# Optimization experiments

Hardware: AMD Instinct MI355X
Metric: run time of the kernel (lower is better)

The kernel has to match this reference:

```python
"""Two-layer bidirectional hybrid encoder trunk (interleaved token mixers + PEER channel mixer).

Layer i uses token mixer (i mod 2): mixer 0 = short gated convolution (LFM2 style),
mixer 1 = windowed grouped-query attention (+-128 tokens) with per-head sink logit and a
shared T5 relative-position bias. Every layer is followed by a product-key expert
retrieval channel mixer (PEER). Pre-RMSNorm, plain residual adds, final RMSNorm.

Input  x: (BATCH, SEQ, D_MODEL) float32
Output  : (BATCH, SEQ, D_MODEL)
"""
import math
import jax, jax.numpy as jnp
from jax import lax

D_MODEL = 1024
BATCH = 2
SEQ = 8192
DEPTH = 2

N_MIXERS = 2
N_CONV_LAYERS = (DEPTH + N_MIXERS - 1) // N_MIXERS
N_ATTN_LAYERS = DEPTH // N_MIXERS
CONV_WIDTH = 3
N_HEADS = 16
N_KV_HEADS = 4
HEAD_DIM = D_MODEL // N_HEADS
GROUP = N_HEADS // N_KV_HEADS
WINDOW = 128
BLOCK = 128
NEG_INF = -1e30
N_BUCKETS = 32
MAX_DISTANCE = 128
PEER_HEADS = 8
N_KEYS = 128
N_EXPERTS = N_KEYS * N_KEYS
PEER_TOPK = 16
QUERY_DIM = 256
SUB_DIM = QUERY_DIM // 2
PEER_CHUNK = 128
RMS_EPS = 1e-6


def _rmsnorm(x, g):
    xf = x.astype(jnp.float32)
    y = xf * lax.rsqrt(jnp.mean(xf * xf, axis=-1, keepdims=True) + RMS_EPS)
    return (y * g.astype(jnp.float32)).astype(x.dtype)


def _short_conv_mixer(x, w_in, w_conv, w_out):
    gate_b, gate_c, h = jnp.split(x @ w_in, 3, axis=-1)
    y = lax.conv_general_dilated(
        gate_c * h, w_conv[:, None, :].astype(h.dtype),
        window_strides=(1,), padding=((CONV_WIDTH // 2, CONV_WIDTH // 2),),
        dimension_numbers=("NWC", "WIO", "NWC"), feature_group_count=D_MODEL)
    return (gate_b * y) @ w_out


def _t5_bucket(rel):
    half = N_BUCKETS // 2
    max_exact = half // 2
    ret = jnp.where(rel > 0, half, 0)
    n = jnp.abs(rel)
    nf = jnp.maximum(n, 1).astype(jnp.float32)
    large = max_exact + (jnp.log(nf / max_exact) / math.log(MAX_DISTANCE / max_exact)
                         * (half - max_exact)).astype(jnp.int32)
    large = jnp.minimum(large, half - 1)
    return ret + jnp.where(n < max_exact, n, large)


def _windowed_gqa(x, w_qkv, sink, w_o, rel_bias):
    bsz, s, _ = x.shape
    nb = s // BLOCK
    qkv = x @ w_qkv
    q = qkv[..., :N_HEADS * HEAD_DIM].reshape(bsz, nb, BLOCK, N_KV_HEADS, GROUP, HEAD_DIM)
    k = qkv[..., N_HEADS * HEAD_DIM:(N_HEADS + N_KV_HEADS) * HEAD_DIM].reshape(bsz, s, N_KV_HEADS, HEAD_DIM)
    v = qkv[..., (N_HEADS + N_KV_HEADS) * HEAD_DIM:].reshape(bsz, s, N_KV_HEADS, HEAD_DIM)

    def band(t):
        tp = jnp.pad(t, ((0, 0), (BLOCK, BLOCK), (0, 0), (0, 0)))
        tb = tp.reshape(bsz, nb + 2, BLOCK, N_KV_HEADS, HEAD_DIM)
        return jnp.concatenate([tb[:, :-2], tb[:, 1:-1], tb[:, 2:]], axis=2)

    kw, vw = band(k), band(v)
    scores = jnp.einsum("bnqhgd,bnkhd->bnhgqk", q, kw).astype(jnp.float32) / math.sqrt(HEAD_DIM)

    qi = jnp.arange(BLOCK)[:, None]
    kj = jnp.arange(3 * BLOCK)[None, :]
    rel = kj - BLOCK - qi
    bias = rel_bias[_t5_bucket(rel)].astype(jnp.float32)
    bias = jnp.transpose(bias, (2, 0, 1)).reshape(N_KV_HEADS, GROUP, BLOCK, 3 * BLOCK)
    kpos = jnp.arange(nb)[:, None] * BLOCK - BLOCK + jnp.arange(3 * BLOCK)[None, :]
    valid = (jnp.abs(rel) <= WINDOW)[None] & ((kpos >= 0) & (kpos < s))[:, None, :]
    logits = jnp.where(valid[None, :, None, None], scores + bias, NEG_INF)

    sink_logit = jnp.broadcast_to(sink.astype(jnp.float32).reshape(N_KV_HEADS, GROUP, 1, 1),
                                  logits.shape[:-1] + (1,))
    probs = jax.nn.softmax(jnp.concatenate([logits, sink_logit], axis=-1), axis=-1)[..., :-1]
    out = jnp.einsum("bnhgqk,bnkhd->bnqhgd", probs.astype(vw.dtype), vw)
    return out.reshape(bsz, s, N_HEADS * HEAD_DIM) @ w_o


def _peer(xn, w_q, subkeys, u_tab, v_tab):
    bsz, s, d = xn.shape
    t = xn.reshape(-1, d)
    n_tok = t.shape[0]
    q = (t @ w_q).reshape(n_tok, PEER_HEADS, 2, SUB_DIM)
    sc = jnp.einsum("thpd,hpnd->thpn", q, subkeys).astype(jnp.float32)
    sv, si = lax.top_k(sc, PEER_TOPK)
    cand = (sv[:, :, 0, :, None] + sv[:, :, 1, None, :]).reshape(n_tok, PEER_HEADS, PEER_TOPK * PEER_TOPK)
    cidx = (si[:, :, 0, :, None] * N_KEYS + si[:, :, 1, None, :]).reshape(n_tok, PEER_HEADS, PEER_TOPK * PEER_TOPK)
    top_v, pos = lax.top_k(cand, PEER_TOPK)
    idx = jnp.take_along_axis(cidx, pos, axis=-1)
    g = jax.nn.softmax(top_v, axis=-1)

    n_chunks = n_tok // PEER_CHUNK
    n_sel = PEER_HEADS * PEER_TOPK

    def expert_block(args):
        xc, ic, gc = args
        u = jnp.take(u_tab, ic, axis=0)
        h = jnp.einsum("cd,ced->ce", xc, u)
        a = gc.astype(xc.dtype) * jax.nn.gelu(h, approximate=False)
        return jnp.einsum("ce,ced->cd", a, jnp.take(v_tab, ic, axis=0))

    out = lax.map(expert_block, (t.reshape(n_chunks, PEER_CHUNK, d),
                                 idx.reshape(n_chunks, PEER_CHUNK, n_sel),
                                 g.reshape(n_chunks, PEER_CHUNK, n_sel)))
    return out.reshape(bsz, s, d)


def setup_inputs(seed: int = 0) -> dict:
    key = jax.random.key(seed)
    ks = jax.random.split(key, 20)
    D = D_MODEL
    nrm = lambda k, shape, scale: jax.random.normal(k, shape, jnp.float32) * scale
    qkv_cols = (N_HEADS + 2 * N_KV_HEADS) * HEAD_DIM
    return {
        "x": nrm(ks[0], (BATCH, SEQ, D), 1.0),
        "conv_norm_g": 1.0 + nrm(ks[1], (N_CONV_LAYERS, D), 0.02),
        "conv_w_in": nrm(ks[2], (N_CONV_LAYERS, D, 3 * D), D ** -0.5),
        "conv_w": nrm(ks[3], (N_CONV_LAYERS, CONV_WIDTH, D), CONV_WIDTH ** -0.5),
        "conv_w_out": nrm(ks[4], (N_CONV_LAYERS, D, D), D ** -0.5),
        "attn_norm_g": 1.0 + nrm(ks[5], (N_ATTN_LAYERS, D), 0.02),
        "attn_w_qkv": nrm(ks[6], (N_ATTN_LAYERS, D, qkv_cols), D ** -0.5),
        "attn_sink": nrm(ks[7], (N_ATTN_LAYERS, N_HEADS), 0.5),
        "attn_w_o": nrm(ks[8], (N_ATTN_LAYERS, N_HEADS * HEAD_DIM, D), (N_HEADS * HEAD_DIM) ** -0.5),
        "rel_bias": nrm(ks[9], (N_BUCKETS, N_HEADS), 0.1),
        "ffn_norm_g": 1.0 + nrm(ks[10], (DEPTH, D), 0.02),
        "peer_w_q": nrm(ks[11], (DEPTH, D, PEER_HEADS * QUERY_DIM), D ** -0.5),
        "peer_subkeys": nrm(ks[12], (DEPTH, PEER_HEADS, 2, N_KEYS, SUB_DIM), SUB_DIM ** -0.5),
        "peer_u": nrm(ks[13], (DEPTH, N_EXPERTS, D), D ** -0.5),
        "peer_v": nrm(ks[14], (DEPTH, N_EXPERTS, D), D ** -0.5),
        "final_norm_g": 1.0 + nrm(ks[15], (D,), 0.02),
    }


def reference(x, conv_norm_g, conv_w_in, conv_w, conv_w_out, attn_norm_g, attn_w_qkv,
              attn_sink, attn_w_o, rel_bias, ffn_norm_g, peer_w_q, peer_subkeys,
              peer_u, peer_v, final_norm_g):
    for i in range(DEPTH):
        j = i // N_MIXERS
        if i % N_MIXERS == 0:
            x = x + _short_conv_mixer(_rmsnorm(x, conv_norm_g[j]), conv_w_in[j], conv_w[j], conv_w_out[j])
        else:
            x = x + _windowed_gqa(_rmsnorm(x, attn_norm_g[j]), attn_w_qkv[j], attn_sink[j],
                                  attn_w_o[j], rel_bias)
        x = x + _peer(_rmsnorm(x, ffn_norm_g[i]), peer_w_q[i], peer_subkeys[i], peer_u[i], peer_v[i])
    return _rmsnorm(x, final_norm_g)
```

## Files before the change

kernel.hip:

```cpp
#include <hip/hip_runtime.h>
#include <cstdio>
#include <cstdint>
namespace pg8 {
#define PG8_LAS __attribute__((address_space(3)))
typedef unsigned short bf16_t;
typedef short bf16x8 __attribute__((ext_vector_type(8)));
typedef float f32x4 __attribute__((ext_vector_type(4)));
typedef unsigned u32x4 __attribute__((ext_vector_type(4)));
constexpr int BM = 256, BK = 64, HALF = 128, HTB = HALF * BK * 2  , STAGE_BYTES = 8 * HTB, NXCD = 8, WGM = 8;

__host__ __device__ __forceinline__ int lds_byte(int r, int c) { const int st = (r >> 4) * 2 + (c >> 5), rr = r & 15, cc = c & 31, ob = rr * 64 + cc * 2; return st * 1024 + (ob ^ (((ob >> 9) & 1) << 5)); }
__host__ __device__ __forceinline__ void stage_rc(int b, int& R, int& C) { const int st = b / 1024, sb = b % 1024, swz = sb ^ (((sb >> 9) & 1) << 5); R = (st >> 1) * 16 + swz / 64; C = (st & 1) * 32 + (swz % 64) / 2; }
__host__ __device__ __forceinline__ int perm32(int rho) { const int n = rho >> 4, i = rho & 15; return 8 * (i >> 2) + 4 * n + (i & 3); }

struct Unit { int pm, pn; };
struct Gemm { const bf16_t* A; const bf16_t* Bt; int M, N, K; };

struct StaticOrder {
    int nM, nN, nwg, G, c;
    __host__ __device__ void init(int M, int N, int G_, int c_) { nM = M / BM; nN = N / BM; nwg = nM * nN; G = G_; c = c_; }
    __host__ __device__ bool next(int i, Unit& u) const {
        const long L = (long)i * G + c; if (L >= nwg) return false;
        int wgid = (int)L; { const int q = nwg / NXCD, r = nwg % NXCD, xcd = wgid % NXCD, off = wgid / NXCD; wgid = (xcd < r ? xcd * (q + 1) : r * (q + 1) + (xcd - r) * q) + off; }
        const int nig = WGM * nN, gid = wgid / nig, fm = gid * WGM, gsz = (nM - fm) < WGM ? (nM - fm) : WGM;
// ... 252 lines not shown
#pragma unroll
        for (unsigned j = 0; j < 16; ++j) { const unsigned c = xb_ld(&bar[XB_XCNT(j)]); sum += c; cnt += (c > 0u) ? 1u : 0u; mine = (j == x) ? c : mine; }
        if (sum == G) break;
        __builtin_amdgcn_s_sleep(1);
        if ((++sp & 255u) == 0u) { if (xb_ld(&bar[XB_TMO])) break; if (sp > XB_SPIN_CAP) { atomicAdd(&bar[XB_TMO], 1u); break; } }
    }
    nloc = mine > 0u ? mine : 1u; nx = cnt > 0u ? cnt : 1u;
}

__device__ __forceinline__ void xcd_barrier(const XcdBarrier& b) {
    asm volatile("s_waitcnt vmcnt(0)" ::: "memory");
    __syncthreads();
    if (threadIdx.x == 0) {
        unsigned* bar = b.bar;
        __builtin_amdgcn_s_waitcnt(0);
        unsigned nloc = b.st[0], nx = b.st[1];
        if (nloc == 0u) { xcd_barrier_complete(bar, b.x, nloc, nx); b.st[0] = nloc; b.st[1] = nx; }
        const unsigned old = xb_add(&bar[XB_XSUB(b.x)], 1u);
        const unsigned gen = old / nloc;
        if (old + 1u == (gen + 1u) * nloc) {
            __builtin_amdgcn_fence(__ATOMIC_RELEASE, "agent");
            asm volatile("s_waitcnt vmcnt(0)" ::: "memory");
            const unsigned og = xb_add(&bar[XB_TOP], 1u);
            const unsigned tg = og / nx;
            if (og + 1u == (tg + 1u) * nx) xb_add(&bar[XB_TOPGEN], 1u);
            else XB_SPIN(xb_ld(&bar[XB_TOPGEN]) == tg, bar);
            __builtin_amdgcn_fence(__ATOMIC_ACQUIRE, "agent");
            xb_add(&bar[XB_XGEN(b.x)], 1u);
            asm volatile("s_waitcnt vmcnt(0)" ::: "memory");
        } else {
            XB_SPIN(xb_ld(&bar[XB_XGEN(b.x)]) == gen, bar);
            __builtin_amdgcn_fence(__ATOMIC_ACQUIRE, "agent");
            asm volatile("s_waitcnt vmcnt(0)" ::: "memory");
        }
    }
    __syncthreads();
}

DI void p0_transpose_item(const float* W, int K, int N, bf16* WT, LAS float* scr, int item, int lane, const float* gain, int nscaled, float cscale) {
    const int nblk = N / 32, kb = item / nblk, nb = item % nblk, k0 = 64 * kb, n0 = 32 * nb;
    float tv[32];
#pragma unroll
    for (int i = 0; i < 32; ++i) tv[i] = W[(size_t)(k0 + 2 * i + (lane >> 5)) * N + n0 + (lane & 31)];
#pragma unroll
    for (int i = 0; i < 32; ++i) { const int kk = 2 * i + (lane >> 5); float v = tv[i]; if (gain) v *= gain[k0 + kk]; scr[kk * 33 + (lane & 31)] = v; }
    LDS_WAIT();
    const int c = lane & 7;
#pragma unroll
    for (int j = 0; j < 4; ++j) { const int n = (lane >> 3) + 8 * j; const LAS float* s = scr + (8 * c) * 33 + n; const float cs = (n0 + n < nscaled) ? cscale : 1.f;
        v4u o; o.x = pk2(s[0 * 33] * cs, s[1 * 33] * cs); o.y = pk2(s[2 * 33] * cs, s[3 * 33] * cs); o.z = pk2(s[4 * 33] * cs, s[5 * 33] * cs); o.w = pk2(s[6 * 33] * cs, s[7 * 33] * cs);
        *(v4u*)(WT + (size_t)(n0 + n) * K + k0 + 8 * c) = o; }
    LDS_WAIT();
}
struct P0Args { const float *x, *conv_g, *w_in, *w_out, *attn_g, *w_qkv, *w_o, *ffn_g, *w_pq, *subk, *pu, *pv;
                bf16 *WinT, *WoutT, *WqkvT, *WoT, *WpqT, *SKb; unsigned char *U8, *V8; bf16* XB; float* SS0; };
DI void p0_prologue(const P0Args& a, LAS unsigned char* lds, int vcu, int G, int wave, int lane, int tid) {
    LAS float* scr = (LAS float*)(lds + wave * 16384);
    const int gw = vcu * NWAVES + wave, NGW = G * NWAVES;
    constexpr int I_IN = 16 * (NIN / 32), I_OUT = 16 * (D / 32), I_QKV = 16 * (NQKV / 32), I_O = I_OUT;
    constexpr int NITEMS = I_IN + I_OUT + I_QKV + I_O;
    for (int it = gw; it < NITEMS; it += NGW) {
        int r = it;
        if (r < I_IN) { p0_transpose_item(a.w_in, D, NIN, a.WinT, scr, r, lane, a.conv_g, 0, 1.f); continue; } r -= I_IN;
        if (r < I_OUT) { p0_transpose_item(a.w_out, D, D, a.WoutT, scr, r, lane, nullptr, 0, 1.f); continue; } r -= I_OUT;
        if (r < I_QKV) { p0_transpose_item(a.w_qkv, D, NQKV, a.WqkvT, scr, r, lane, a.attn_g, 1024, QSCALE); continue; } r -= I_QKV;
        p0_transpose_item(a.w_o, D, D, a.WoT, scr, r, lane, nullptr, 0, 1.f);
    }
    { const int fr = lane & 15, fq = lane >> 4;
      for (int task = gw; task < 2 * 16 * 8 * 16; task += NGW) { const int kc = task & 15, nt = (task >> 4) & 7, hp = (task >> 7) & 15, l = task >> 11;
        const float* skp = a.subk + ((size_t)(l * 16 + hp) * 128 + nt * 16 + fr) * 128 + fq * 8;
        bf16x8 bfr[4];
#pragma unroll
        for (int ks = 0; ks < 4; ++ks) { const f32x4 v0 = *(const f32x4*)(skp + ks * 32), v1 = *(const f32x4*)(skp + ks * 32 + 4);
            v4u w; w.x = pk2(v0[0], v0[1]); w.y = pk2(v0[2], v0[3]); w.z = pk2(v1[0], v1[1]); w.w = pk2(v1[2], v1[3]); bfr[ks] = __builtin_bit_cast(bf16x8, w); }
#pragma unroll 1
        for (int kt = 0; kt < 4; ++kt) { const int k0 = kc * 64 + kt * 16;
            const float* wp = a.w_pq + ((size_t)l * D + k0 + fr) * NPQ + hp * 128 + fq * 8;
            f32x4 acc = {0.f, 0.f, 0.f, 0.f};
#pragma unroll
            for (int ks = 0; ks < 4; ++ks) { const f32x4 v0 = *(const f32x4*)(wp + ks * 32), v1 = *(const f32x4*)(wp + ks * 32 + 4);
                v4u w; w.x = pk2(v0[0], v0[1]); w.y = pk2(v0[2], v0[3]); w.z = pk2(v1[0], v1[1]); w.w = pk2(v1[2], v1[3]);
                acc = __builtin_amdgcn_mfma_f32_16x16x32_bf16(__builtin_bit_cast(bf16x8, w), bfr[ks], acc, 0, 0, 0); }
            const f32x4 g = *(const f32x4*)(a.ffn_g + l * D + k0 + 4 * fq); acc = acc * g;
            v2u o; o.x = pk2(acc[0], acc[1]); o.y = pk2(acc[2], acc[3]);
            *(v2u*)(a.WpqT + ((size_t)l * NPQ + hp * 128 + nt * 16 + fr) * D + k0 + 4 * fq) = o; } } }
    const size_t gt = (size_t)vcu * (NWAVES * 64) + tid, NGT = (size_t)G * NWAVES * 64;
    { const size_t gwv = (size_t)gw, NB = (size_t)2 * NEXP * D / 2048;
      for (size_t blk = gwv; blk < 2 * NB; blk += (size_t)NGW) { const bool isv = blk >= NB; const size_t bb = isv ? blk - NB : blk; const int layer = (int)(bb / (NB / 2));
        const float* src = (isv ? a.pv : a.pu) + bb * 2048; unsigned char* dst = (isv ? a.V8 : a.U8) + bb * 2048;
        f32x4 v[8];
#pragma unroll
        for (int j = 0; j < 8; ++j) v[j] = __builtin_nontemporal_load((const f32x4*)(src + 256 * j) + lane);
#pragma unroll
        for (int j = 0; j < 8; ++j) { unsigned w;
            if (isv) { const f32x4 t = v[j] * 1024.0f; int wi = __builtin_amdgcn_cvt_pk_fp8_f32(t[0], t[1], 0, false); wi = __builtin_amdgcn_cvt_pk_fp8_f32(t[2], t[3], wi, true); w = (unsigned)wi; }
            else { const f32x4 g = *((const f32x4*)(a.ffn_g + layer * D + 256 * (j & 3)) + lane); const f32x4 t = v[j] * g * 512.0f; w = 0u;
#pragma unroll
                for (int e = 0; e < 4; ++e) { const int qi = (int)__builtin_rintf(fminf(fmaxf(t[e], -127.f), 127.f)); w |= ((unsigned)qi & 0xffu) << (8 * e); } }
            *((unsigned*)(dst + 256 * j) + lane) = w; } } }
    for (int m0 = 2 * gw; m0 < T; m0 += 2 * NGW) {
        f32x4 v[2][4]; float s2[2];
#pragma unroll
        for (int r = 0; r < 2; ++r)
#pragma unroll
            for (int j = 0; j < 4; ++j) v[r][j] = *((const f32x4*)(a.x + (size_t)(m0 + r) * D) + lane + 64 * j);
#pragma unroll
        for (int r = 0; r < 2; ++r) { float s = 0.f;
#pragma unroll
            for (int j = 0; j < 4; ++j) s += (v[r][j][0] * v[r][j][0] + v[r][j][1] * v[r][j][1]) + (v[r][j][2] * v[r][j][2] + v[r][j][3] * v[r][j][3]);
            s2[r] = wave_sum(s); }
#pragma unroll
        for (int r = 0; r < 2; ++r) { const int m = m0 + r;
            v2u* o8 = (v2u*)(a.XB + (size_t)m * D) + lane;
#pragma unroll
            for (int j = 0; j < 4; ++j) { v2u w; w.x = pk2(v[r][j][0], v[r][j][1]); w.y = pk2(v[r][j][2], v[r][j][3]); o8[64 * j] = w; }
            if (lane < 4) { f32x4 z = {0.f, 0.f, 0.f, 0.f}; ((f32x4*)(a.SS0 + (size_t)(2 * T + m) * 16))[lane] = z; ((f32x4*)(a.SS0 + (size_t)(4 * T + m) * 16))[lane] = z;
                if (lane == 0) z[0] = s2[r]; ((f32x4*)(a.SS0 + (size_t)m * 16))[lane] = z; } }
    }
}

DI void conv_gate_phase(const bf16* G1, const float* cw, bf16* Y, int vcu, int G, int tid) {
    const size_t gt = (size_t)vcu * (NWAVES * 64) + tid, NGT = (size_t)G * NWAVES * 64;
    for (size_t c = gt; c < (size_t)T * (D / 8); c += NGT) {
        const int t = (int)(c / (D / 8)), d0 = (int)(c % (D / 8)) * 8, ts = t % SEQ;
        const v4u gb = *(const v4u*)(G1 + (size_t)t * NIN + d0);
        float acc[8];
#pragma unroll
        for (int i = 0; i < 8; ++i) acc[i] = 0.f;
#pragma unroll
        for (int w = 0; w < 3; ++w) { const int tt = ts + w - 1;
            if (tt >= 0 && tt < SEQ) {
                const v4u gc = *(const v4u*)(G1 + (size_t)(t + w - 1) * NIN + D + d0), hh = *(const v4u*)(G1 + (size_t)(t + w - 1) * NIN + 2 * D + d0);
                const f32x4 w0 = *(const f32x4*)(cw + w * D + d0), w1 = *(const f32x4*)(cw + w * D + d0 + 4);
                acc[0] += w0[0] * (bf_lo(gc.x) * bf_lo(hh.x)); acc[1] += w0[1] * (bf_hi(gc.x) * bf_hi(hh.x));
                acc[2] += w0[2] * (bf_lo(gc.y) * bf_lo(hh.y)); acc[3] += w0[3] * (bf_hi(gc.y) * bf_hi(hh.y));
                acc[4] += w1[0] * (bf_lo(gc.z) * bf_lo(hh.z)); acc[5] += w1[1] * (bf_hi(gc.z) * bf_hi(hh.z));
                acc[6] += w1[2] * (bf_lo(gc.w) * bf_lo(hh.w)); acc[7] += w1[3] * (bf_hi(gc.w) * bf_hi(hh.w)); } }
        v4u o; o.x = pk2(acc[0] * bf_lo(gb.x), acc[1] * bf_hi(gb.x)); o.y = pk2(acc[2] * bf_lo(gb.y), acc[3] * bf_hi(gb.y));
        o.z = pk2(acc[4] * bf_lo(gb.z), acc[5] * bf_hi(gb.z)); o.w = pk2(acc[6] * bf_lo(gb.w), acc[7] * bf_hi(gb.w));
        *(v4u*)(Y + (size_t)t * D + d0) = o;
    }
}

template <int CTRL> DI unsigned dppu(unsigned v) { return (unsigned)__builtin_amdgcn_update_dpp(0, (int)v, CTRL, 0xf, 0xf, false); }
DI unsigned umax(unsigned a, unsigned b) { return a > b ? a : b; }
DI unsigned umin(unsigned a, unsigned b) { return a < b ? a : b; }
DI unsigned rowmax_u(unsigned v) { v = umax(v, dppu<0x128>(v)); v = umax(v, dppu<0x124>(v)); v = umax(v, dppu<0x122>(v)); v = umax(v, dppu<0x121>(v)); return v; }
DI float rowsum_f(float v) { v += __uint_as_float(dppu<0x128>(__float_as_uint(v))); v += __uint_as_float(dppu<0x124>(__float_as_uint(v))); v += __uint_as_float(dppu<0x122>(__float_as_uint(v))); v += __uint_as_float(dppu<0x121>(__float_as_uint(v))); return v; }
DI unsigned f2key(float f) { const unsigned u = __float_as_uint(f); return u ^ ((unsigned)((int)u >> 31) | 0x80000000u); }
DI float key2f(unsigned k) { const unsigned u = (k & 0x80000000u) ? (k ^ 0x80000000u) : ~k; return __uint_as_float(u); }
DI unsigned cand_ij(int c) {
    unsigned i, j;
// ... 116 lines not shown
    }
};
struct OneUnit { pg8::Unit u;
    DI bool next(int i, pg8::Unit& o) const { if (i != 0) return false; o = u; return true; }
    DI void a_ready(const pg8::Unit&) const {}
    DI void done(const pg8::Unit&) const {}
};

DI float dot8(v4u x, v4u u, float acc) {
    acc += bf_lo(x.x) * bf_lo(u.x); acc += bf_hi(x.x) * bf_hi(u.x); acc += bf_lo(x.y) * bf_lo(u.y); acc += bf_hi(x.y) * bf_hi(u.y);
    acc += bf_lo(x.z) * bf_lo(u.z); acc += bf_hi(x.z) * bf_hi(u.z); acc += bf_lo(x.w) * bf_lo(u.w); acc += bf_hi(x.w) * bf_hi(u.w);
    return acc;
}
DI void fma8(float* acc, float a, v4u v) {
    acc[0] += a * bf_lo(v.x); acc[1] += a * bf_hi(v.x); acc[2] += a * bf_lo(v.y); acc[3] += a * bf_hi(v.y);
    acc[4] += a * bf_lo(v.z); acc[5] += a * bf_hi(v.z); acc[6] += a * bf_lo(v.w); acc[7] += a * bf_hi(v.w);
}
DI f32x2 fp8lo(unsigned w) { return __builtin_amdgcn_cvt_pk_f32_fp8((int)w, false); }
DI f32x2 fp8hi(unsigned w) { return __builtin_amdgcn_cvt_pk_f32_fp8((int)w, true); }

template <int CTRL> DI float dppf(float v) { return __uint_as_float(dppu<CTRL>(__float_as_uint(v))); }
constexpr int XG = 8, XNG = T / XG;
DI unsigned wave_ticket(unsigned* head, int lane) {
    unsigned v = 0u; if (lane == 0) v = __hip_atomic_fetch_add(head, 1u, __ATOMIC_RELAXED, __HIP_MEMORY_SCOPE_AGENT);
    return (unsigned)__builtin_amdgcn_readfirstlane((int)v);
}
struct USmall { int i0, i1; v4u xa, xb; };
DI void u_small(USmall& S, const unsigned short* IDX, const bf16* XB, int t, int s, int lane) {
    S.i0 = IDX[(size_t)t * 128 + lane]; S.i1 = IDX[(size_t)t * 128 + 64 + lane];
    const v4u* xr = (const v4u*)(XB + (size_t)t * D + 128 * s + 16 * (lane & 7)); S.xa = xr[0]; S.xb = xr[1];
}
DI void u_token(USmall& SC, const v4u (&GC)[16], const USmall& SN, v4u (&GN)[16], const unsigned char* U8s, const unsigned short* IDX, const bf16* XB, float* HPs, int t, int t2, int s, int lane) {
    const int g = lane >> 3, k = lane & 7;
    const v4u xa = SC.xa, xb = SC.xb;
    float xv[16];
    xv[0] = bf_lo(xa.x); xv[1] = bf_hi(xa.x); xv[2] = bf_lo(xa.y); xv[3] = bf_hi(xa.y); xv[4] = bf_lo(xa.z); xv[5] = bf_hi(xa.z); xv[6] = bf_lo(xa.w); xv[7] = bf_hi(xa.w);
    xv[8] = bf_lo(xb.x); xv[9] = bf_hi(xb.x); xv[10] = bf_lo(xb.y); xv[11] = bf_hi(xb.y); xv[12] = bf_lo(xb.z); xv[13] = bf_hi(xb.z); xv[14] = bf_lo(xb.w); xv[15] = bf_hi(xb.w);
    float am = 0.f;
#pragma unroll
    for (int i = 0; i < 16; ++i) am = fmaxf(am, __builtin_fabsf(xv[i]));
    am = fmaxf(am, dppf<0xB1>(am)); am = fmaxf(am, dppf<0x4E>(am)); am = fmaxf(am, dppf<0x141>(am));
    am = fmaxf(am, 1e-20f);
    const float qs = 127.0f / am, dq = am * (1.0f / (127.0f * 512.0f));
    unsigned xq[4];
#pragma unroll
    for (int q = 0; q < 4; ++q) { unsigned w = 0u;
#pragma unroll
        for (int e = 0; e < 4; ++e) { const int qi = (int)__builtin_rintf(xv[4 * q + e] * qs); w |= ((unsigned)qi & 0xffu) << (8 * e); }
        xq[q] = w; }
    u_small(SC, IDX, XB, t2, s, lane);
    int p[16];
#pragma unroll
    for (int i = 0; i < 16; ++i) {
        const unsigned idx = (unsigned)__builtin_amdgcn_ds_bpermute((8 * (i & 7) + g) * 4, i < 8 ? SN.i0 : SN.i1);
        GN[i] = *(const v4u*)(U8s + (idx * 1024u + 16u * (unsigned)k));
        int a0 = __builtin_amdgcn_sdot4((int)xq[0], (int)GC[i][0], 0, false), a1 = __builtin_amdgcn_sdot4((int)xq[1], (int)GC[i][1], 0, false);
        a0 = __builtin_amdgcn_sdot4((int)xq[2], (int)GC[i][2], a0, false); a1 = __builtin_amdgcn_sdot4((int)xq[3], (int)GC[i][3], a1, false);
        p[i] = a0 + a1;
        __builtin_amdgcn_sched_barrier(0); }
    const bool h4 = k >= 4, h1 = k & 1, h2 = k & 2;
    int q8[8], q4[4], q2[2];
#pragma unroll
    for (int j = 0; j < 8; ++j) { const int keep = h4 ? p[8 + j] : p[j], send = h4 ? p[j] : p[8 + j]; q8[j] = keep + (int)dppu<0x141>((unsigned)send); }
#pragma unroll
    for (int j = 0; j < 4; ++j) { const int keep = h1 ? q8[4 + j] : q8[j], send = h1 ? q8[j] : q8[4 + j]; q4[j] = keep + (int)dppu<0xB1>((unsigned)send); }
#pragma unroll
    for (int j = 0; j < 2; ++j) { const int keep = h2 ? q4[2 + j] : q4[j], send = h2 ? q4[j] : q4[2 + j]; q2[j] = keep + (int)dppu<0x4E>((unsigned)send); }
    const int ib = (h4 ? 8 : 0) + (h1 ? 4 : 0) + (h2 ? 2 : 0);
    HPs[(size_t)t * 128 + 8 * ib + g] = (float)q2[0] * dq; HPs[(size_t)t * 128 + 8 * ib + 8 + g] = (float)q2[1] * dq;
}
struct VSmall { int i0, i1; float a0, a1; f32x2 xo; };
DI void v_small(VSmall& S, const unsigned short* IDX, const float* A, const float* xf, int t, int s, int lane) {
    S.i0 = IDX[(size_t)t * 128 + lane]; S.i1 = IDX[(size_t)t * 128 + 64 + lane]; S.a0 = A[(size_t)t * 128 + lane]; S.a1 = A[(size_t)t * 128 + 64 + lane];
    S.xo = *(const f32x2*)(xf + (size_t)t * D + 128 * s + 16 * (lane & 7) + ((lane & 8) ? 8 : 0) + ((lane & 16) ? 4 : 0) + ((lane & 32) ? 2 : 0));
}
template <bool FINAL>
DI void v_token(VSmall& SC, const v4u (&GC)[16], const VSmall& SN, v4u (&GN)[16], const unsigned char* V8s, const unsigned short* IDX, const float* A, float* xf, bf16* XB, float* ss_out,
                int t, int t2, int s, int lane) {
    const int g = lane >> 3, k = lane & 7;
    const bool b3 = lane & 8, b4 = lane & 16, b5 = lane & 32;
    float av[16];
#pragma unroll
    for (int i = 0; i < 16; ++i) av[i] = __uint_as_float((unsigned)__builtin_amdgcn_ds_bpermute((8 * (i & 7) + g) * 4, (int)__float_as_uint(i < 8 ? SC.a0 : SC.a1)));
    f32x2 o = SC.xo;
    v_small(SC, IDX, A, xf, t2, s, lane);
    f32x2 acc[8];
#pragma unroll
    for (int i = 0; i < 8; ++i) acc[i] = (f32x2){0.f, 0.f};
#pragma unroll
    for (int i = 0; i < 16; ++i) {
        const unsigned idx = (unsigned)__builtin_amdgcn_ds_bpermute((8 * (i & 7) + g) * 4, i < 8 ? SN.i0 : SN.i1);
        GN[i] = *(const v4u*)(V8s + (idx * 1024u + 16u * (unsigned)k));
        const f32x2 a2 = {av[i], av[i]};
#pragma unroll
        for (int q = 0; q < 4; ++q) { acc[2 * q] = __builtin_elementwise_fma(a2, fp8lo(GC[i][q]), acc[2 * q]); acc[2 * q + 1] = __builtin_elementwise_fma(a2, fp8hi(GC[i][q]), acc[2 * q + 1]); }
        __builtin_amdgcn_sched_barrier(0); }
    float v[16];
#pragma unroll
    for (int i = 0; i < 8; ++i) { v[2 * i] = acc[i].x; v[2 * i + 1] = acc[i].y; }
    float v8[8], v4[4], v2[2];
#pragma unroll
    for (int j = 0; j < 8; ++j) { const float keep = b3 ? v[8 + j] : v[j], send = b3 ? v[j] : v[8 + j]; v8[j] = keep + __shfl_xor(send, 8); }
#pragma unroll
    for (int j = 0; j < 4; ++j) { const float keep = b4 ? v8[4 + j] : v8[j], send = b4 ? v8[j] : v8[4 + j]; v4[j] = keep + __shfl_xor(send, 16); }
#pragma unroll
    for (int j = 0; j < 2; ++j) { const float keep = b5 ? v4[2 + j] : v4[j], send = b5 ? v4[j] : v4[2 + j]; v2[j] = keep + __shfl_xor(send, 32); }
    const int col = 128 * s + 16 * k + (b3 ? 8 : 0) + (b4 ? 4 : 0) + (b5 ? 2 : 0);
    float* xo = xf + (size_t)t * D + col;
    o.x += v2[0]; o.y += v2[1];
    *(f32x2*)xo = o;
    if (!FINAL) *(unsigned*)(XB + (size_t)t * D + col) = pk2(o.x, o.y);
    const float sq = wave_sum(o.x * o.x + o.y * o.y);
    if (lane == 0) ss_out[(size_t)t * 16 + s] = sq;
}
template <int PASS, bool FINAL>
DI void sliced_pass(const unsigned char* TAB, const unsigned short* IDX, const bf16* XBc, bf16* XBw, float* HP, const float* A, float* xf, float* ss_out,
                    unsigned* heads, unsigned* census, volatile LAS unsigned* slot, int wave, int lane, int tid) {
    const int own = (int)(xb_xcc_id() & 7u);
    __syncthreads();
    if (tid == 0) { unsigned all = 1u;
#pragma unroll 1
        for (int q = 0; q < 8; ++q) { const unsigned n = xb_ld(census + XB_XCNT(q)) + xb_ld(census + XB_XCNT(q + 8)); all &= (n > 0u) ? 1u : 0u; }
        slot[1] = all; }
    __syncthreads();
    const int nds = slot[1] ? 1 : 8;
#pragma unroll 1
    for (int ds = 0; ds < nds; ++ds) { const int s = (own + ds) & 7;
        unsigned* head = heads + 64 * s; const unsigned char* Ts = TAB + 128 * s; float* HPs = HP + (size_t)s * T * 128;
        unsigned tk = wave_ticket(head, lane);
        if (tk >= (unsigned)XNG) continue;
        unsigned nxt = wave_ticket(head, lane);
#define TOK_AT(dj) ((j + (dj) < XG) ? (int)tk * XG + j + (dj) : (nxt < (unsigned)XNG ? (int)nxt * XG + j + (dj) - XG : (int)tk * XG + XG - 1))
        int j = 0;
        if (PASS == 0) {
            USmall S0, S1; v4u G0[16], G1[16];
            u_small(S0, IDX, XBc, (int)tk * XG, s, lane); u_small(S1, IDX, XBc, (int)tk * XG + 1, s, lane);
            { const int g = lane >> 3, k = lane & 7;
#pragma unroll
              for (int i = 0; i < 16; ++i) { const unsigned idx = (unsigned)__builtin_amdgcn_ds_bpermute((8 * (i & 7) + g) * 4, i < 8 ? S0.i0 : S0.i1); G0[i] = *(const v4u*)(Ts + (idx * 1024u + 16u * (unsigned)k)); } }
            for (;;) {
#pragma unroll 1
                for (j = 0; j < XG; j += 2) {
                    u_token(S0, G0, S1, G1, Ts, IDX, XBc, HPs, (int)tk * XG + j, TOK_AT(2), s, lane);
                    { const int jj = j; j = jj + 1; const int t3 = TOK_AT(2); j = jj; u_token(S1, G1, S0, G0, Ts, IDX, XBc, HPs, (int)tk * XG + j + 1, t3, s, lane); } }
                if (nxt >= (unsigned)XNG) break; tk = nxt; nxt = wave_ticket(head, lane); }
        } else {
            VSmall S0, S1; v4u G0[16], G1[16];
            v_small(S0, IDX, A, xf, (int)tk * XG, s, lane); v_small(S1, IDX, A, xf, (int)tk * XG + 1, s, lane);
            { const int g = lane >> 3, k = lane & 7;
#pragma unroll
              for (int i = 0; i < 16; ++i) { const unsigned idx = (unsigned)__builtin_amdgcn_ds_bpermute((8 * (i & 7) + g) * 4, i < 8 ? S0.i0 : S0.i1); G0[i] = *(const v4u*)(Ts + (idx * 1024u + 16u * (unsigned)k)); } }
            for (;;) {
#pragma unroll 1
                for (j = 0; j < XG; j += 2) {
                    v_token<FINAL>(S0, G0, S1, G1, Ts, IDX, A, xf, XBw, ss_out, (int)tk * XG + j, TOK_AT(2), s, lane);
                    { const int jj = j; j = jj + 1; const int t3 = TOK_AT(2); j = jj; v_token<FINAL>(S1, G1, S0, G0, Ts, IDX, A, xf, XBw, ss_out, (int)tk * XG + j + 1, t3, s, lane); } }
                if (nxt >= (unsigned)XNG) break; tk = nxt; nxt = wave_ticket(head, lane); }
        }
#undef TOK_AT
    }
}
DI void reduce_phase(const float* HP, const float* GATE, const float* ss_in, float* A, int vcu, int G, int tid) {
    const size_t gt = (size_t)vcu * (NWAVES * 64) + tid, NGT = (size_t)G * NWAVES * 64;
    for (size_t c = gt; c < (size_t)T * 128; c += NGT) { float h = 0.f;
#pragma unroll
        for (int s = 0; s < 8; ++s) h += HP[(size_t)s * T * 128 + c];
        h *= pg8::row_rstd(ss_in, (int)(c >> 7));
        A[c] = (1.0f / 1024.0f) * GATE[c] * (0.5f * h * (1.f + erff(h * 0.70710678118654752f))); }
}
DI void final_phase(const float* ss, float* xf, const float* fin_g, int vcu, int G, int wave, int lane) {
    for (int m = vcu * NWAVES + wave; m < T; m += G * NWAVES) { const float rf = pg8::row_rstd(ss, m);
        f32x4* xr = (f32x4*)(xf + (size_t)m * D) + lane;
#pragma unroll
        for (int j = 0; j < 4; ++j) xr[64 * j] = xr[64 * j] * rf * *((const f32x4*)fin_g + lane + 64 * j); }
}

DI int t5_bucket(int rel) {
    const int n = rel < 0 ? -rel : rel; int b;
    if (n < 8) b = n; else if (n < 12) b = 8; else if (n < 16) b = 9; else if (n < 23) b = 10; else if (n < 32) b = 11; else if (n < 46) b = 12; else if (n < 64) b = 13; else if (n < 91) b = 14; else b = 15;
    return b + (rel > 0 ? 16 : 0);
}
DI int crow(int reg, int h) { return (reg & 3) + 8 * (reg >> 2) + 4 * h; }
constexpr int AT_KL = 0, AT_KSTR = 144, AT_VT = 384 * AT_KSTR  , AT_VSTR = 776, AT_BT = AT_VT + 64 * AT_VSTR  , AT_END = AT_BT + 4 * 512 * 4;
static_assert(AT_END <= RING_BYTES, "attention LDS");
DI void attn_phase(const bf16* Qg, const bf16* Kg, const bf16* Vg, bf16* AO, const float* rel_bias, const float* sink, LAS unsigned char* lds, int vcu, int G, int wave, int lane, int tid) {
    const int r = lane & 31, h = lane >> 5;
    for (int unit = vcu; unit < BATCH * 4 * (SEQ / 128); unit += G) {
        const int b = unit / 256, kvh = (unit % 256) / 64, blk = unit % 64;
        __syncthreads();
        for (int c = tid; c < 384 * 8; c += NWAVES * 64) { const int row = c >> 3, c8 = c & 7, ts = blk * 128 - 128 + row;
            v4u kv = {0u, 0u, 0u, 0u}, vv = {0u, 0u, 0u, 0u};
            if (ts >= 0 && ts < SEQ) { const size_t g = (size_t)(b * SEQ + ts) * 256 + kvh * 64 + c8 * 8; kv = *(const v4u*)(Kg + g); vv = *(const v4u*)(Vg + g); }
            *(LAS v4u*)(lds + AT_KL + row * AT_KSTR + c8 * 16) = kv;
            LAS unsigned short* vt = (LAS unsigned short*)(lds + AT_VT) + (c8 * 8) * (AT_VSTR / 2) + row;
            vt[0 * (AT_VSTR / 2)] = (unsigned short)(vv.x & 0xffffu); vt[1 * (AT_VSTR / 2)] = (unsigned short)(vv.x >> 16);
            vt[2 * (AT_VSTR / 2)] = (unsigned short)(vv.y & 0xffffu); vt[3 * (AT_VSTR / 2)] = (unsigned short)(vv.y >> 16);
            vt[4 * (AT_VSTR / 2)] = (unsigned short)(vv.z & 0xffffu); vt[5 * (AT_VSTR / 2)] = (unsigned short)(vv.z >> 16);
            vt[6 * (AT_VSTR / 2)] = (unsigned short)(vv.w & 0xffffu); vt[7 * (AT_VSTR / 2)] = (unsigned short)(vv.w >> 16); }
        for (int c = tid; c < 4 * 512; c += NWAVES * 64) { const int g = c >> 9, i = c & 511, rel = i - 255;
            float v = NEGBIG; if (rel >= -128 && rel <= 128) v = rel_bias[t5_bucket(rel) * 16 + kvh * 4 + g] * LOG2E;
            *(LAS float*)(lds + AT_BT + c * 4) = v; }
        __syncthreads();
        const int g = wave >> 1, qh = wave & 1, head = kvh * 4 + g;
        const float sinkl = sink[head] * LOG2E;
        bf16x8 qf[2][4];
#pragma unroll
        for (int qt = 0; qt < 2; ++qt)
#pragma unroll
            for (int s = 0; s < 4; ++s) qf[qt][s] = *(const bf16x8*)(Qg + (size_t)(b * SEQ + blk * 128 + qh * 64 + qt * 32 + r) * D + head * 64 + s * 16 + h * 8);
        float m[2] = {sinkl, sinkl}, l[2] = {0.f, 0.f};
        f32x16 o[2][2];
#pragma unroll
        for (int qt = 0; qt < 2; ++qt)
#pragma unroll
            for (int dt = 0; dt < 2; ++dt)
#pragma unroll
                for (int i = 0; i < 16; ++i) o[qt][dt][i] = 0.f;
        int kt_lo = 2 * qh, kt_hi = 2 * qh + 9;
        if (blk == 0 && kt_lo < 4) kt_lo = 4;
        if (blk == SEQ / 128 - 1 && kt_hi > 7) kt_hi = 7;
#pragma unroll 1
        for (int kt = kt_lo; kt <= kt_hi; ++kt) {
            bf16x8 kf[4];
#pragma unroll
            for (int s = 0; s < 4; ++s) kf[s] = *(const LAS bf16x8*)(lds + AT_KL + (32 * kt + r) * AT_KSTR + s * 32 + h * 16);
            bf16x8 vf[2][2];
#pragma unroll
// ... 55 lines not shown
    unsigned* ctl = (unsigned*)(ws + WS_CTL);
    const float* x = args.in[0]; const float* conv_g = args.in[1]; const float* w_in = args.in[2]; const float* conv_w = args.in[3]; const float* w_out = args.in[4];
    const float* attn_g = args.in[5]; const float* w_qkv = args.in[6]; const float* sink = args.in[7]; const float* w_o = args.in[8]; const float* rel_bias = args.in[9];
    const float* ffn_g = args.in[10]; const float* w_pq = args.in[11]; const float* subk = args.in[12]; const float* pu = args.in[13]; const float* pv = args.in[14]; const float* fin_g = args.in[15];
    float* out = args.out;
    bf16* WinT = (bf16*)(ws + WS_WIN); bf16* WoutT = (bf16*)(ws + WS_WOUT); bf16* WqkvT = (bf16*)(ws + WS_WQKV); bf16* WoT = (bf16*)(ws + WS_WO); bf16* WpqT = (bf16*)(ws + WS_WPQ); bf16* SKb = (bf16*)(ws + WS_SK);
    float* SS = (float*)(ws + WS_SS); unsigned short* IDX = (unsigned short*)(ws + WS_IDX); float* HP = (float*)(ws + WS_HP); float* AA = (float*)(ws + WS_A); float* GATE = (float*)(ws + WS_GATE);
    bf16* XB = (bf16*)(ws + WS_XB); bf16* Y = (bf16*)(ws + WS_Y); unsigned char* U8 = ws + WS_U; unsigned char* V8 = ws + WS_V;
    bf16* G1 = (bf16*)(ws + WS_G1); bf16* PQ = (bf16*)(ws + WS_PQ); bf16* Qb = (bf16*)(ws + WS_Q); bf16* Kb = (bf16*)(ws + WS_K); bf16* VVb = (bf16*)(ws + WS_VV); bf16* AO = (bf16*)(ws + WS_AO);
    float* SS0 = SS; float* SS1 = SS + (size_t)T * 16; float* SS2 = SS + (size_t)2 * T * 16; float* SS3 = SS + (size_t)3 * T * 16; float* SS4 = SS + (size_t)4 * T * 16;

    for (int u = tid; u < (LDS_BYTES - LDSCTL_OFF) / 4; u += NWAVES * 64) ((LAS unsigned*)(lds + LDSCTL_OFF))[u] = 0u;
    __syncthreads();
    XcdBarrier bar; bar.bar = ctl + CW_BAR; bar.x = 0; bar.st = nullptr;
    if (!MK_PER_PHASE) bar = xcd_barrier_post(ctl + CW_BAR, MISC + 8);
    const int lo = args.ph_lo, hi = args.ph_hi;
#define IN(k) (lo <= (k) && (k) < hi)
#define SEAM(k) do { if (IN(k) && IN((k) + 1)) xcd_barrier(bar); } while (0)

    if (IN(0)) REPS(0) {
        P0Args a{x, conv_g, w_in, w_out, attn_g, w_qkv, w_o, ffn_g, w_pq, subk, pu, pv, WinT, WoutT, WqkvT, WoT, WpqT, SKb, U8, V8, XB, SS0};
        p0_prologue(a, lds, vcu, G, wave, lane, tid);
    }
    SEAM(0);
    if (IN(1)) REPS(1) {
        pg8::Gemm g{XB, WinT, T, NIN, D}; pg8::StaticOrder S; S.init(T, NIN, G, bx);
        pg8::EpiBf16RS E{G1, NIN, NIN / 256, nullptr, nullptr, 0, SS0};
        pg8::gemm_phase<pg8::EpiBf16RS, pg8::StaticOrder, true, true>(lds, g, S, E);
    }
    SEAM(1);
    if (IN(2)) REPS(2) conv_gate_phase(G1, conv_w, Y, vcu, G, tid);
    SEAM(2);
    if (IN(3)) REPS(3) {
        pg8::Gemm g{Y, WoutT, T, D, D}; pg8::StaticOrder S; S.init(T, D, G, bx);
        pg8::EpiResid E{x, out, XB, SS1};
        pg8::gemm_phase<pg8::EpiResid, pg8::StaticOrder, true, true>(lds, g, S, E);
    }
    SEAM(3);
    if (IN(4)) {
        pg8::Gemm g{XB, WpqT, T, NPQ, D}; pg8::StaticOrder S; S.init(T, NPQ, G, bx); EpiRoute E{SS1, IDX, GATE}; pg8::Unit uu;
        for (int i = 0; S.next(i, uu); ++i) { OneUnit O{uu}; pg8::gemm_phase<EpiRoute, OneUnit, false, true>(lds, g, O, E); }
    }
    SEAM(4);
    if (IN(6)) sliced_pass<0, false>(U8, IDX, XB, XB, HP, AA, out, SS2, ctl + CW_WQ + 64 * 0, ctl + CW_BAR, MISC + 12, wave, lane, tid);
    SEAM(6);
    if (IN(7)) reduce_phase(HP, GATE, SS1, AA, vcu, G, tid);
    SEAM(7);
    if (IN(8)) sliced_pass<1, false>(V8, IDX, XB, XB, HP, AA, out, SS2, ctl + CW_WQ + 64 * 8, ctl + CW_BAR, MISC + 12, wave, lane, tid);
    SEAM(8);
    if (IN(9)) REPS(9) {
        pg8::Gemm g{XB, WqkvT, T, NQKV, D}; pg8::StaticOrder S; S.init(T, NQKV, G, bx);
        pg8::EpiBf16RS E{Qb, D, 4, Kb, VVb, 256, SS2};
        pg8::gemm_phase<pg8::EpiBf16RS, pg8::StaticOrder, true, true>(lds, g, S, E);
    }
    SEAM(9);
    if (IN(10)) REPS(10) attn_phase(Qb, Kb, VVb, AO, rel_bias, sink, lds, vcu, G, wave, lane, tid);
    SEAM(10);
    if (IN(11)) {
        pg8::Gemm g{AO, WoT, T, D, D}; pg8::StaticOrder S; S.init(T, D, G, bx);
        pg8::EpiResid E{out, out, XB, SS3};
        pg8::gemm_phase<pg8::EpiResid, pg8::StaticOrder, true, true>(lds, g, S, E);
    }
    SEAM(11);
    if (IN(12)) {
        pg8::Gemm g{XB, WpqT + (size_t)NPQ * D, T, NPQ, D}; pg8::StaticOrder S; S.init(T, NPQ, G, bx); EpiRoute E{SS3, IDX, GATE}; pg8::Unit uu;
        for (int i = 0; S.next(i, uu); ++i) { OneUnit O{uu}; pg8::gemm_phase<EpiRoute, OneUnit, false, true>(lds, g, O, E); }
    }
    SEAM(12);
    if (IN(14)) sliced_pass<0, true>(U8 + (size_t)NEXP * D, IDX, XB, XB, HP, AA, out, SS4, ctl + CW_WQ + 64 * 16, ctl + CW_BAR, MISC + 12, wave, lane, tid);
    SEAM(14);
    if (IN(15)) reduce_phase(HP, GATE, SS3, AA, vcu, G, tid);
    SEAM(15);
    if (IN(16)) sliced_pass<1, true>(V8 + (size_t)NEXP * D, IDX, XB, XB, HP, AA, out, SS4, ctl + CW_WQ + 64 * 24, ctl + CW_BAR, MISC + 12, wave, lane, tid);
    SEAM(16);
    if (IN(17)) final_phase(SS4, out, fin_g, vcu, G, wave, lane);
#undef IN
#undef SEAM
}

extern "C" void kernel_launch(void* const* d_in, const int* in_sizes, int n_in, void* d_out, int out_size, void* d_ws, size_t ws_size, hipStream_t stream) {
    static int grid = 0;
    if (grid == 0) {
        if (n_in != 16 || in_sizes[0] != T * D || out_size != T * D || ws_size < WS_END) { fprintf(stderr, "kernel_launch: unexpected shapes (n_in %d, in0 %d, out %d, ws %zu)\n", n_in, n_in > 0 ? in_sizes[0] : -1, out_size, ws_size); grid = -1; return; }
        int dev = 0, cus = 0, per_cu = 0;
        if (hipGetDevice(&dev) != hipSuccess || hipDeviceGetAttribute(&cus, hipDeviceAttributeMultiprocessorCount, dev) != hipSuccess) { grid = -1; return; }
        if (hipFuncSetAttribute((const void*)fwd_kernel, hipFuncAttributeMaxDynamicSharedMemorySize, LDS_BYTES) != hipSuccess) { fprintf(stderr, "kernel_launch: hipFuncSetAttribute failed\n"); grid = -1; return; }
        if (hipOccupancyMaxActiveBlocksPerMultiprocessor(&per_cu, (const void*)fwd_kernel, NWAVES * 64, LDS_BYTES) != hipSuccess || per_cu < 1) { fprintf(stderr, "kernel_launch: occupancy query says %d blocks per CU\n", per_cu); (void)hipGetLastError(); grid = -1; return; }
        grid = cus;
    }
    if (grid < 0) return;
    (void)hipMemsetAsync((char*)d_ws + WS_CTL, 0, CTL_ZERO_BYTES, stream);
    Args a{};
    for (int i = 0; i < 16; ++i) a.in[i] = (const float*)d_in[i];
    a.out = (float*)d_out; a.ws = (unsigned char*)d_ws;
#if MK_PER_PHASE
    for (int p = 0; p < NPH; ++p) { a.ph_lo = p; a.ph_hi = p + 1; hipLaunchKernelGGL(fwd_kernel, dim3(grid), dim3(NWAVES * 64), LDS_BYTES, stream, a); }
#else
    a.ph_lo = 0; a.ph_hi = NPH;
    hipLaunchKernelGGL(fwd_kernel, dim3(grid), dim3(NWAVES * 64), LDS_BYTES, stream, a);
#endif
}
```

Baseline: 1.456 ms.

## Defer layer-2 PEER table quantization into QKV phase and streamline reductions

```diff
diff --git a/kernel.hip b/kernel.hip
--- a/kernel.hip
+++ b/kernel.hip
@@ -328,6 +328,21 @@
         *(v4u*)(WT + (size_t)(n0 + n) * K + k0 + 8 * c) = o; }
     LDS_WAIT();
 }
+DI void table_blocks(const float* pu, const float* pv, const float* ffn_g, unsigned char* U8, unsigned char* V8, size_t b0, size_t b1, size_t w, size_t nw, int lane) {
+    constexpr size_t NB = (size_t)2 * NEXP * D / 2048;
+    for (size_t blk = b0 + w; blk < b1; blk += nw) { const bool isv = blk >= NB; const size_t bb = isv ? blk - NB : blk; const int layer = (int)(bb / (NB / 2));
+        const float* src = (isv ? pv : pu) + bb * 2048; unsigned char* dst = (isv ? V8 : U8) + bb * 2048;
+        f32x4 v[8];
+#pragma unroll
+        for (int j = 0; j < 8; ++j) v[j] = __builtin_nontemporal_load((const f32x4*)(src + 256 * j) + lane);
+#pragma unroll
+        for (int j = 0; j < 8; ++j) { unsigned wd;
+            if (isv) { const f32x4 t = v[j] * 1024.0f; int wi = __builtin_amdgcn_cvt_pk_fp8_f32(t[0], t[1], 0, false); wi = __builtin_amdgcn_cvt_pk_fp8_f32(t[2], t[3], wi, true); wd = (unsigned)wi; }
+            else { const f32x4 g = *((const f32x4*)(ffn_g + layer * D + 256 * (j & 3)) + lane); const f32x4 t = v[j] * g * 512.0f; wd = 0u;
+#pragma unroll
+                for (int e = 0; e < 4; ++e) { const int qi = (int)__builtin_rintf(fminf(fmaxf(t[e], -127.f), 127.f)); wd |= ((unsigned)qi & 0xffu) << (8 * e); } }
+            *((unsigned*)(dst + 256 * j) + lane) = wd; } }
+}
 struct P0Args { const float *x, *conv_g, *w_in, *w_out, *attn_g, *w_qkv, *w_o, *ffn_g, *w_pq, *subk, *pu, *pv;
                 bf16 *WinT, *WoutT, *WqkvT, *WoT, *WpqT, *SKb; unsigned char *U8, *V8; bf16* XB; float* SS0; };
 DI void p0_prologue(const P0Args& a, LAS unsigned char* lds, int vcu, int G, int wave, int lane, int tid) {
@@ -361,19 +376,10 @@
             v2u o; o.x = pk2(acc[0], acc[1]); o.y = pk2(acc[2], acc[3]);
             *(v2u*)(a.WpqT + ((size_t)l * NPQ + hp * 128 + nt * 16 + fr) * D + k0 + 4 * fq) = o; } } }
     const size_t gt = (size_t)vcu * (NWAVES * 64) + tid, NGT = (size_t)G * NWAVES * 64;
-    { const size_t gwv = (size_t)gw, NB = (size_t)2 * NEXP * D / 2048;
-      for (size_t blk = gwv; blk < 2 * NB; blk += (size_t)NGW) { const bool isv = blk >= NB; const size_t bb = isv ? blk - NB : blk; const int layer = (int)(bb / (NB / 2));
-        const float* src = (isv ? a.pv : a.pu) + bb * 2048; unsigned char* dst = (isv ? a.V8 : a.U8) + bb * 2048;
-        f32x4 v[8];
-#pragma unroll
-        for (int j = 0; j < 8; ++j) v[j] = __builtin_nontemporal_load((const f32x4*)(src + 256 * j) + lane);
-#pragma unroll
-        for (int j = 0; j < 8; ++j) { unsigned w;
-            if (isv) { const f32x4 t = v[j] * 1024.0f; int wi = __builtin_amdgcn_cvt_pk_fp8_f32(t[0], t[1], 0, false); wi = __builtin_amdgcn_cvt_pk_fp8_f32(t[2], t[3], wi, true); w = (unsigned)wi; }
-            else { const f32x4 g = *((const f32x4*)(a.ffn_g + layer * D + 256 * (j & 3)) + lane); const f32x4 t = v[j] * g * 512.0f; w = 0u;
-#pragma unroll
-                for (int e = 0; e < 4; ++e) { const int qi = (int)__builtin_rintf(fminf(fmaxf(t[e], -127.f), 127.f)); w |= ((unsigned)qi & 0xffu) << (8 * e); } }
-            *((unsigned*)(dst + 256 * j) + lane) = w; } } }
+    { constexpr size_t NB = (size_t)2 * NEXP * D / 2048;
+      table_blocks(a.pu, a.pv, a.ffn_g, a.U8, a.V8, 0, NB / 2, (size_t)gw, (size_t)NGW, lane);
+      table_blocks(a.pu, a.pv, a.ffn_g, a.U8, a.V8, NB, 2 * NB, (size_t)gw, (size_t)NGW, lane);
+      if (G != 256) table_blocks(a.pu, a.pv, a.ffn_g, a.U8, a.V8, NB / 2, NB, (size_t)gw, (size_t)NGW, lane); }
     for (int m0 = 2 * gw; m0 < T; m0 += 2 * NGW) {
         f32x4 v[2][4]; float s2[2];
 #pragma unroll
@@ -596,27 +602,32 @@
     int p[16];
 #pragma unroll
     for (int i = 0; i < 16; ++i) {
-        const unsigned idx = (unsigned)__builtin_amdgcn_ds_bpermute((8 * (i & 7) + g) * 4, i < 8 ? SN.i0 : SN.i1);
+        const unsigned idx = (unsigned)__builtin_amdgcn_ds_bpermute((8 * g + (i & 7)) * 4, i < 8 ? SN.i0 : SN.i1);
         GN[i] = *(const v4u*)(U8s + (idx * 1024u + 16u * (unsigned)k));
         int a0 = __builtin_amdgcn_sdot4((int)xq[0], (int)GC[i][0], 0, false), a1 = __builtin_amdgcn_sdot4((int)xq[1], (int)GC[i][1], 0, false);
         a0 = __builtin_amdgcn_sdot4((int)xq[2], (int)GC[i][2], a0, false); a1 = __builtin_amdgcn_sdot4((int)xq[3], (int)GC[i][3], a1, false);
         p[i] = a0 + a1;
         __builtin_amdgcn_sched_barrier(0); }
-    const bool h4 = k >= 4, h1 = k & 1, h2 = k & 2;
+    const bool h4 = k >= 4, h2 = k & 2, h1 = k & 1;
     int q8[8], q4[4], q2[2];
 #pragma unroll
     for (int j = 0; j < 8; ++j) { const int keep = h4 ? p[8 + j] : p[j], send = h4 ? p[j] : p[8 + j]; q8[j] = keep + (int)dppu<0x141>((unsigned)send); }
 #pragma unroll
-    for (int j = 0; j < 4; ++j) { const int keep = h1 ? q8[4 + j] : q8[j], send = h1 ? q8[j] : q8[4 + j]; q4[j] = keep + (int)dppu<0xB1>((unsigned)send); }
-#pragma unroll
-    for (int j = 0; j < 2; ++j) { const int keep = h2 ? q4[2 + j] : q4[j], send = h2 ? q4[j] : q4[2 + j]; q2[j] = keep + (int)dppu<0x4E>((unsigned)send); }
-    const int ib = (h4 ? 8 : 0) + (h1 ? 4 : 0) + (h2 ? 2 : 0);
-    HPs[(size_t)t * 128 + 8 * ib + g] = (float)q2[0] * dq; HPs[(size_t)t * 128 + 8 * ib + 8 + g] = (float)q2[1] * dq;
+    for (int j = 0; j < 4; ++j) { const int keep = h2 ? q8[4 + j] : q8[j], send = h2 ? q8[j] : q8[4 + j]; q4[j] = keep + (int)dppu<0x4E>((unsigned)send); }
+#pragma unroll
+    for (int j = 0; j < 2; ++j) { const int keep = h1 ? q4[2 + j] : q4[j], send = h1 ? q4[j] : q4[2 + j]; q2[j] = keep + (int)dppu<0xB1>((unsigned)send); }
+    *(f32x2*)(HPs + (size_t)t * 128 + (h4 ? 64 : 0) + 8 * g + 2 * (k & 3)) = (f32x2){(float)q2[0] * dq, (float)q2[1] * dq};
+}
+DI float wave_sum_dpp63(float v) {
+    v += dppf<0xB1>(v); v += dppf<0x4E>(v); v += dppf<0x141>(v); v += dppf<0x140>(v);
+    v += __uint_as_float((unsigned)__builtin_amdgcn_update_dpp(0, (int)__float_as_uint(v), 0x142, 0xa, 0xf, false));
+    v += __uint_as_float((unsigned)__builtin_amdgcn_update_dpp(0, (int)__float_as_uint(v), 0x143, 0xc, 0xf, false));
+    return v;
 }
 struct VSmall { int i0, i1; float a0, a1; f32x2 xo; };
 DI void v_small(VSmall& S, const unsigned short* IDX, const float* A, const float* xf, int t, int s, int lane) {
     S.i0 = IDX[(size_t)t * 128 + lane]; S.i1 = IDX[(size_t)t * 128 + 64 + lane]; S.a0 = A[(size_t)t * 128 + lane]; S.a1 = A[(size_t)t * 128 + 64 + lane];
-    S.xo = *(const f32x2*)(xf + (size_t)t * D + 128 * s + 16 * (lane & 7) + ((lane & 8) ? 8 : 0) + ((lane & 16) ? 4 : 0) + ((lane & 32) ? 2 : 0));
+    S.xo = *(const f32x2*)(xf + (size_t)t * D + 128 * s + 2 * lane);
 }
 template <bool FINAL>
 DI void v_token(VSmall& SC, const v4u (&GC)[16], const VSmall& SN, v4u (&GN)[16], const unsigned char* V8s, const unsigned short* IDX, const float* A, float* xf, bf16* XB, float* ss_out,
@@ -625,7 +636,7 @@
     const bool b3 = lane & 8, b4 = lane & 16, b5 = lane & 32;
     float av[16];
 #pragma unroll
-    for (int i = 0; i < 16; ++i) av[i] = __uint_as_float((unsigned)__builtin_amdgcn_ds_bpermute((8 * (i & 7) + g) * 4, (int)__float_as_uint(i < 8 ? SC.a0 : SC.a1)));
+    for (int i = 0; i < 16; ++i) av[i] = __uint_as_float((unsigned)__builtin_amdgcn_ds_bpermute((8 * g + (i & 7)) * 4, (int)__float_as_uint(i < 8 ? SC.a0 : SC.a1)));
     f32x2 o = SC.xo;
     v_small(SC, IDX, A, xf, t2, s, lane);
     f32x2 acc[8];
@@ -633,7 +644,7 @@
     for (int i = 0; i < 8; ++i) acc[i] = (f32x2){0.f, 0.f};
 #pragma unroll
     for (int i = 0; i < 16; ++i) {
-        const unsigned idx = (unsigned)__builtin_amdgcn_ds_bpermute((8 * (i & 7) + g) * 4, i < 8 ? SN.i0 : SN.i1);
+        const unsigned idx = (unsigned)__builtin_amdgcn_ds_bpermute((8 * g + (i & 7)) * 4, i < 8 ? SN.i0 : SN.i1);
         GN[i] = *(const v4u*)(V8s + (idx * 1024u + 16u * (unsigned)k));
         const f32x2 a2 = {av[i], av[i]};
 #pragma unroll
@@ -644,18 +655,20 @@
     for (int i = 0; i < 8; ++i) { v[2 * i] = acc[i].x; v[2 * i + 1] = acc[i].y; }
     float v8[8], v4[4], v2[2];
 #pragma unroll
-    for (int j = 0; j < 8; ++j) { const float keep = b3 ? v[8 + j] : v[j], send = b3 ? v[j] : v[8 + j]; v8[j] = keep + __shfl_xor(send, 8); }
+    for (int j = 0; j < 8; ++j) { const float keep = b3 ? v[8 + j] : v[j], send = b3 ? v[j] : v[8 + j]; v8[j] = keep + dppf<0x128>(send); }
 #pragma unroll
     for (int j = 0; j < 4; ++j) { const float keep = b4 ? v8[4 + j] : v8[j], send = b4 ? v8[j] : v8[4 + j]; v4[j] = keep + __shfl_xor(send, 16); }
 #pragma unroll
     for (int j = 0; j < 2; ++j) { const float keep = b5 ? v4[2 + j] : v4[j], send = b5 ? v4[j] : v4[2 + j]; v2[j] = keep + __shfl_xor(send, 32); }
-    const int col = 128 * s + 16 * k + (b3 ? 8 : 0) + (b4 ? 4 : 0) + (b5 ? 2 : 0);
+    const int tl = (8 * k + (b3 ? 4 : 0) + (b4 ? 2 : 0) + (b5 ? 1 : 0)) * 4;
+    const float s0 = __uint_as_float((unsigned)__builtin_amdgcn_ds_permute(tl, (int)__float_as_uint(v2[0]))), s1 = __uint_as_float((unsigned)__builtin_amdgcn_ds_permute(tl, (int)__float_as_uint(v2[1])));
+    const int col = 128 * s + 2 * lane;
     float* xo = xf + (size_t)t * D + col;
-    o.x += v2[0]; o.y += v2[1];
+    o.x += s0; o.y += s1;
     *(f32x2*)xo = o;
     if (!FINAL) *(unsigned*)(XB + (size_t)t * D + col) = pk2(o.x, o.y);
-    const float sq = wave_sum(o.x * o.x + o.y * o.y);
-    if (lane == 0) ss_out[(size_t)t * 16 + s] = sq;
+    const float sq = wave_sum_dpp63(o.x * o.x + o.y * o.y);
+    if (lane == 63) ss_out[(size_t)t * 16 + s] = sq;
 }
 template <int PASS, bool FINAL>
 DI void sliced_pass(const unsigned char* TAB, const unsigned short* IDX, const bf16* XBc, bf16* XBw, float* HP, const float* A, float* xf, float* ss_out,
@@ -681,7 +694,7 @@
             u_small(S0, IDX, XBc, (int)tk * XG, s, lane); u_small(S1, IDX, XBc, (int)tk * XG + 1, s, lane);
             { const int g = lane >> 3, k = lane & 7;
 #pragma unroll
-              for (int i = 0; i < 16; ++i) { const unsigned idx = (unsigned)__builtin_amdgcn_ds_bpermute((8 * (i & 7) + g) * 4, i < 8 ? S0.i0 : S0.i1); G0[i] = *(const v4u*)(Ts + (idx * 1024u + 16u * (unsigned)k)); } }
+              for (int i = 0; i < 16; ++i) { const unsigned idx = (unsigned)__builtin_amdgcn_ds_bpermute((8 * g + (i & 7)) * 4, i < 8 ? S0.i0 : S0.i1); G0[i] = *(const v4u*)(Ts + (idx * 1024u + 16u * (unsigned)k)); } }
             for (;;) {
 #pragma unroll 1
                 for (j = 0; j < XG; j += 2) {
@@ -693,7 +706,7 @@
             v_small(S0, IDX, A, xf, (int)tk * XG, s, lane); v_small(S1, IDX, A, xf, (int)tk * XG + 1, s, lane);
             { const int g = lane >> 3, k = lane & 7;
 #pragma unroll
-              for (int i = 0; i < 16; ++i) { const unsigned idx = (unsigned)__builtin_amdgcn_ds_bpermute((8 * (i & 7) + g) * 4, i < 8 ? S0.i0 : S0.i1); G0[i] = *(const v4u*)(Ts + (idx * 1024u + 16u * (unsigned)k)); } }
+              for (int i = 0; i < 16; ++i) { const unsigned idx = (unsigned)__builtin_amdgcn_ds_bpermute((8 * g + (i & 7)) * 4, i < 8 ? S0.i0 : S0.i1); G0[i] = *(const v4u*)(Ts + (idx * 1024u + 16u * (unsigned)k)); } }
             for (;;) {
 #pragma unroll 1
                 for (j = 0; j < XG; j += 2) {
@@ -713,10 +726,16 @@
         A[c] = (1.0f / 1024.0f) * GATE[c] * (0.5f * h * (1.f + erff(h * 0.70710678118654752f))); }
 }
 DI void final_phase(const float* ss, float* xf, const float* fin_g, int vcu, int G, int wave, int lane) {
-    for (int m = vcu * NWAVES + wave; m < T; m += G * NWAVES) { const float rf = pg8::row_rstd(ss, m);
-        f32x4* xr = (f32x4*)(xf + (size_t)m * D) + lane;
-#pragma unroll
-        for (int j = 0; j < 4; ++j) xr[64 * j] = xr[64 * j] * rf * *((const f32x4*)fin_g + lane + 64 * j); }
+    for (int m0 = 2 * (vcu * NWAVES + wave); m0 < T; m0 += 2 * G * NWAVES) {
+        f32x4 v[2][4]; float rf[2];
+#pragma unroll
+        for (int r = 0; r < 2; ++r) { rf[r] = pg8::row_rstd(ss, m0 + r);
+#pragma unroll
+            for (int j = 0; j < 4; ++j) v[r][j] = *((const f32x4*)(xf + (size_t)(m0 + r) * D) + lane + 64 * j); }
+#pragma unroll
+        for (int r = 0; r < 2; ++r)
+#pragma unroll
+            for (int j = 0; j < 4; ++j) *((f32x4*)(xf + (size_t)(m0 + r) * D) + lane + 64 * j) = v[r][j] * rf[r] * *((const f32x4*)fin_g + lane + 64 * j); }
 }
 
 DI int t5_bucket(int rel) {
@@ -878,6 +897,7 @@
         pg8::Gemm g{XB, WqkvT, T, NQKV, D}; pg8::StaticOrder S; S.init(T, NQKV, G, bx);
         pg8::EpiBf16RS E{Qb, D, 4, Kb, VVb, 256, SS2};
         pg8::gemm_phase<pg8::EpiBf16RS, pg8::StaticOrder, true, true>(lds, g, S, E);
+        if (G == 256 && bx >= 128) { constexpr size_t NB = (size_t)2 * NEXP * D / 2048; table_blocks(pu, pv, ffn_g, U8, V8, NB / 2, NB, (size_t)((bx - 128) * NWAVES + wave), (size_t)128 * NWAVES, lane); }
     }
     SEAM(9);
     if (IN(10)) REPS(10) attn_phase(Qb, Kb, VVb, AO, rel_bias, sink, lds, vcu, G, wave, lane, tid);
```

After: 1.408 ms. 1.03x faster.
